# Kernel tuning notes

Hardware: AMD Instinct MI355X
Metric: run time of the kernel (lower is better)

Reference implementation:

```python
"""Hybrid chunk-causal streaming encoder block.

Inputs:  x (BATCH, SEQ, D_MODEL) float32; positions (BATCH, SEQ) int32 absolute stream frame indices.
Per layer l:
  h   = RMSNorm(x)
  cols = h @ W_in   (one combined input projection, columns partitioned among MLA, GLA and branch gates)
  y_A = multi-head latent attention (low-rank q / kv latents, decoupled rotary key), block-causal over CHUNK-frame chunks
  y_B = gated linear attention (low-rank data-dependent decay), chunk-level forward recurrence
  x   = x + W_out( sigmoid(c_A) * (y_A W_A) + sigmoid(c_B) * (y_B W_B) )
  x   = x + PEER(RMSNorm(x))   product-key retrieval over PEER_NKEYS**2 single-neuron experts
Output: RMSNorm_final(x), shape (BATCH, SEQ, D_MODEL).
"""
import jax
import jax.numpy as jnp
from jax import lax
import numpy as np

D_MODEL = 1024
BATCH = 2
SEQ = 8192
DEPTH = 1

CHUNK = 64
Q_BLOCK = 128
EPS = 1e-6
ROPE_THETA = 10000.0

MLA_HEADS = 8
MLA_Q_RANK = 384
MLA_KV_RANK = 256
MLA_NOPE = 64
MLA_ROPE = 32
MLA_V = 64

GLA_HEADS = 4
GLA_DK = 64
GLA_DV = 128
GLA_GATE_RANK = 16
GLA_TAU = 16.0

N_BRANCH = 2

PEER_HEADS = 8
PEER_NKEYS = 128
PEER_HALF = 128
PEER_TOPK = 16
PEER_BLOCK = 128
PEER_EXPERTS = PEER_NKEYS * PEER_NKEYS

IN_SIZES = (MLA_Q_RANK, MLA_KV_RANK, MLA_ROPE, GLA_HEADS * GLA_DK, GLA_HEADS * GLA_DK, GLA_HEADS * GLA_DV, GLA_GATE_RANK, GLA_HEADS * GLA_DV, N_BRANCH * D_MODEL)
IN_WIDTH = sum(IN_SIZES)


def _split_points():
    return [int(s) for s in np.cumsum(IN_SIZES)[:-1]]


def rms_norm(x, g):
    xf = x.astype(jnp.float32)
    y = xf * lax.rsqrt(jnp.mean(xf * xf, axis=-1, keepdims=True) + EPS)
    return (y * g.astype(jnp.float32)).astype(x.dtype)


def apply_rope(x, positions):
    half = x.shape[-1] // 2
    inv_freq = ROPE_THETA ** (-jnp.arange(half, dtype=jnp.float32) / half)
    ang = positions.astype(jnp.float32)[:, :, None, None] * inv_freq
    cos, sin = jnp.cos(ang), jnp.sin(ang)
    xf = x.astype(jnp.float32)
    x1, x2 = xf[..., :half], xf[..., half:]
    return jnp.concatenate([x1 * cos - x2 * sin, x2 * cos + x1 * sin], axis=-1).astype(x.dtype)


def mla_attention(q_lat, kv_lat, k_rope, positions, g_q, w_qb, g_kv, w_kvb):
    B, S, _ = q_lat.shape
    H = MLA_HEADS
    dqk = MLA_NOPE + MLA_ROPE
    q = (rms_norm(q_lat, g_q) @ w_qb).reshape(B, S, H, dqk)
    q = jnp.concatenate([q[..., :MLA_NOPE], apply_rope(q[..., MLA_NOPE:], positions)], axis=-1)
    kv = (rms_norm(kv_lat, g_kv) @ w_kvb).reshape(B, S, H, MLA_NOPE + MLA_V)
    k_nope, v = kv[..., :MLA_NOPE], kv[..., MLA_NOPE:]
    k_pe = apply_rope(k_rope[:, :, None, :], positions)
    k = jnp.concatenate([k_nope, jnp.broadcast_to(k_pe, (B, S, H, MLA_ROPE))], axis=-1)
    scale = dqk ** -0.5
    nb = S // Q_BLOCK
    qb = q.reshape(B, nb, Q_BLOCK, H, dqk).transpose(1, 0, 2, 3, 4)
    key_chunk = jnp.arange(S) // CHUNK

    def block(args):
        qi, i = args
        q_chunk = (i * Q_BLOCK + jnp.arange(Q_BLOCK)) // CHUNK
        s = jnp.einsum('bqhd,bkhd->bhqk', qi, k, preferred_element_type=jnp.float32) * scale
        mask = key_chunk[None, :] <= q_chunk[:, None]
        s = jnp.where(mask[None, None], s, -1e30)
        p = jax.nn.softmax(s, axis=-1)
        return jnp.einsum('bhqk,bkhd->bqhd', p.astype(v.dtype), v)

    out = lax.map(block, (qb, jnp.arange(nb)))
    return out.transpose(1, 0, 2, 3, 4).reshape(B, S, H * MLA_V)


def gla_mixer(q, k, v, gate_lr, out_gate, w_a2, b_a2, g_gn):
    B, S, _ = q.shape
    H, dk, dv = GLA_HEADS, GLA_DK, GLA_DV
    nc = S // CHUNK
    f32 = jnp.float32
    qc = q.astype(f32).reshape(B, nc, CHUNK, H, dk) * (dk ** -0.5)
    kc = k.astype(f32).reshape(B, nc, CHUNK, H, dk)
    vc = v.astype(f32).reshape(B, nc, CHUNK, H, dv)
    log_a = jax.nn.log_sigmoid((gate_lr @ w_a2 + b_a2).astype(f32)) / GLA_TAU
    log_a = log_a.reshape(B, nc, CHUNK, H, dk)
    cum = jnp.cumsum(log_a, axis=2)
    cum_last = cum[:, :, -1]
    k_dec = kc * jnp.exp(cum_last[:, :, None] - cum)
    d_state = jnp.einsum('bclhk,bclhv->bchkv', k_dec, vc)
    chunk_decay = jnp.exp(cum_last)

    def step(state, inp):
        dec, ds = inp
        new = dec[..., None] * state + ds
        return new, new

    s0 = jnp.zeros((B, H, dk, dv), f32)
    _, states = lax.scan(step, s0, (chunk_decay.transpose(1, 0, 2, 3), d_state.transpose(1, 0, 2, 3, 4)))
    o = jnp.einsum('bclhk,cbhkv->bclhv', qc, states)
    o = o * lax.rsqrt(jnp.mean(o * o, axis=-1, keepdims=True) + EPS) * g_gn.astype(f32)
    o = o.reshape(B, S, H * dv) * jax.nn.silu(out_gate.astype(f32))
    return o.astype(q.dtype)


def peer_ffn(h, w_q, sub_keys, u_tab, v_tab):
    B, S, D = h.shape
    T = B * S
    PH, K = PEER_HEADS, PEER_TOPK
    hf = h.reshape(T, D)
    q = (hf @ w_q).reshape(T, PH, 2, PEER_HALF)
    scores = jnp.einsum('thpd,hpnd->thpn', q, sub_keys, preferred_element_type=jnp.float32)
    s, idx = lax.top_k(scores, K)
    cand = (s[:, :, 0, :, None] + s[:, :, 1, None, :]).reshape(T, PH, K * K)
    cand_idx = (idx[:, :, 0, :, None] * PEER_NKEYS + idx[:, :, 1, None, :]).reshape(T, PH, K * K)
    best, pos = lax.top_k(cand, K)
    expert = jnp.take_along_axis(cand_idx, pos, axis=-1)
    gate = jax.nn.softmax(best, axis=-1)
    nb = T // PEER_BLOCK

    def block(args):
        xb, eb, gb = args
        u = jnp.take(u_tab, eb, axis=0)
        a = jax.nn.gelu(jnp.einsum('td,thkd->thk', xb, u, preferred_element_type=jnp.float32), approximate=False)
        c = (a * gb).astype(h.dtype)
        return jnp.einsum('thk,thkd->td', c, jnp.take(v_tab, eb, axis=0))

    y = lax.map(block, (hf.reshape(nb, PEER_BLOCK, D), expert.reshape(nb, PEER_BLOCK, PH, K), gate.reshape(nb, PEER_BLOCK, PH, K)))
    return y.reshape(B, S, D)


def setup_inputs(seed: int = 0) -> dict:
    key = jax.random.key(seed)
    ks = jax.random.split(key, 24)
    L, D = DEPTH, D_MODEL
    f32 = jnp.float32

    def nrm(k, shape, fan_in):
        return jax.random.normal(k, shape, f32) * (fan_in ** -0.5)

    def gain(k, shape):
        return 1.0 + 0.01 * jax.random.normal(k, shape, f32)

    x = jax.random.normal(ks[0], (BATCH, SEQ, D), f32)
    offset = jax.random.randint(ks[1], (BATCH, 1), 0, 4096, dtype=jnp.int32)
    positions = offset + jnp.arange(SEQ, dtype=jnp.int32)[None, :]
    return {
        'x': x,
        'positions': positions,
        'g_mix': gain(ks[2], (L, D)),
        'w_in': nrm(ks[3], (L, D, IN_WIDTH), D),
        'g_q_lat': gain(ks[4], (L, MLA_Q_RANK)),
        'w_qb': nrm(ks[5], (L, MLA_Q_RANK, MLA_HEADS * (MLA_NOPE + MLA_ROPE)), MLA_Q_RANK),
        'g_kv_lat': gain(ks[6], (L, MLA_KV_RANK)),
        'w_kvb': nrm(ks[7], (L, MLA_KV_RANK, MLA_HEADS * (MLA_NOPE + MLA_V)), MLA_KV_RANK),
        'w_a2': nrm(ks[8], (L, GLA_GATE_RANK, GLA_HEADS * GLA_DK), GLA_GATE_RANK),
        'b_a2': 0.1 * jax.random.normal(ks[9], (L, GLA_HEADS * GLA_DK), f32),
        'g_gla': gain(ks[10], (L, GLA_HEADS, GLA_DV)),
        'w_branch_a': nrm(ks[11], (L, MLA_HEADS * MLA_V, D), MLA_HEADS * MLA_V),
        'w_branch_b': nrm(ks[12], (L, GLA_HEADS * GLA_DV, D), GLA_HEADS * GLA_DV),
        'w_out': nrm(ks[13], (L, D, D), D),
        'g_ffn': gain(ks[14], (L, D)),
        'w_peer_q': nrm(ks[15], (L, D, PEER_HEADS * 2 * PEER_HALF), D),
        'peer_sub_keys': nrm(ks[16], (L, PEER_HEADS, 2, PEER_NKEYS, PEER_HALF), PEER_HALF),
        'peer_u': nrm(ks[17], (L, PEER_EXPERTS, D), D),
        'peer_v': nrm(ks[18], (L, PEER_EXPERTS, D), PEER_HEADS * PEER_TOPK),
        'g_final': gain(ks[19], (D,)),
    }


def reference(x, positions, g_mix, w_in, g_q_lat, w_qb, g_kv_lat, w_kvb, w_a2, b_a2, g_gla, w_branch_a, w_branch_b, w_out, g_ffn, w_peer_q, peer_sub_keys, peer_u, peer_v, g_final):
    B, S, D = x.shape
    pts = _split_points()
    for l in range(DEPTH):
        h = rms_norm(x, g_mix[l])
        proj = h @ w_in[l]
        q_lat, kv_lat, k_rope, gq, gk, gv, g_lr, g_out, br = jnp.split(proj, pts, axis=-1)
        y_a = mla_attention(q_lat, kv_lat, k_rope, positions, g_q_lat[l], w_qb[l], g_kv_lat[l], w_kvb[l])
        y_b = gla_mixer(gq, gk, gv, g_lr, g_out, w_a2[l], b_a2[l], g_gla[l])
        gates = jax.nn.sigmoid(br.astype(jnp.float32)).reshape(B, S, N_BRANCH, D)
        merged = gates[:, :, 0] * (y_a @ w_branch_a[l]) + gates[:, :, 1] * (y_b @ w_branch_b[l])
        x = x + merged.astype(x.dtype) @ w_out[l]
        x = x + peer_ffn(rms_norm(x, g_ffn[l]), w_peer_q[l], peer_sub_keys[l], peer_u[l], peer_v[l])
    return rms_norm(x, g_final)
```

## Files before the change

### kernel.hip

```cpp
#include <hip/hip_runtime.h>
#include <cstdio>
#include <cstdint>
#include <cstring>
#include <math.h>

#ifndef MK_N_LAUNCHES
#define MK_N_LAUNCHES 1
#endif
constexpr int N_PHASES = 13;

typedef unsigned short bf16_t;
constexpr int SEQ = 8192, DM = 1024, M_ = 16384, NCH = 128;
constexpr float EPS = 1e-6f;
constexpr int PB_LD = 2816, PA_LD = 1536;
constexpr int PB_BR = 0, PB_GOUT = 2048, PB_GQ = 2560;
constexpr int PA_GV = 0, PA_GK = 512, PA_QLAT = 768, PA_KVLAT = 1152, PA_KROPE = 1408, PA_GLR = 1440;
constexpr int NPROJ = 4352;
constexpr float CQ = 0.10206207261596577f * 1.4426950408889634f;

constexpr size_t MiB = 1u << 20;
constexpr size_t WS_CTL = 0, CTL_ZERO_BYTES = 256 * 1024;
constexpr size_t WS_SSQ = 1 * MiB, WS_SSKV = WS_SSQ + 65536, WS_SSX1 = WS_SSKV + 65536, WS_SS2 = WS_SSX1 + 65536, WS_C128 = WS_SS2 + 65536  , WS_CB = 136 * MiB  , WS_ZP = 56 * MiB  , WS_COS = 2 * MiB, WS_SIN = 3 * MiB;
constexpr size_t WS_DECAY = 1 * MiB + 512 * 1024;
constexpr size_t WS_WIN = 4 * MiB, WS_WQB = 13 * MiB, WS_WKVB = 14 * MiB, WS_WA = 15 * MiB, WS_WB = 16 * MiB, WS_WOUT = 17 * MiB, WS_WPQ = 19 * MiB, WS_KEYS = 23 * MiB;
// ... 3 lines not shown
constexpr size_t WS_END = 256 * MiB;

#define GAS __attribute__((address_space(1)))
#define LAS __attribute__((address_space(3)))
typedef float f32x4 __attribute__((ext_vector_type(4)));
typedef unsigned u32x4 __attribute__((ext_vector_type(4)));
typedef unsigned u32x2 __attribute__((ext_vector_type(2)));

__device__ __forceinline__ float bf2f(bf16_t h) { return __uint_as_float(((unsigned)h) << 16); }
__device__ __forceinline__ unsigned f2bf_u(float f) { unsigned u = __float_as_uint(f); return (u + 0x7fffu + ((u >> 16) & 1u)) >> 16; }
__device__ __forceinline__ bf16_t f2bf(float f) { return (bf16_t)f2bf_u(f); }
__device__ __forceinline__ unsigned pk2(float lo, float hi) { return f2bf_u(lo) | (f2bf_u(hi) << 16); }
__device__ __forceinline__ float wave_sum(float v) {
#pragma unroll
    for (int o = 1; o < 64; o <<= 1) v += __shfl_xor(v, o);
    return v;
}
__device__ __forceinline__ float sigmoidf_(float x) { return 1.f / (1.f + __expf(-x)); }

namespace pg8 {
#define PG8_LAS __attribute__((address_space(3)))
typedef short bf16x8 __attribute__((ext_vector_type(8)));
constexpr int BM = 256, BK = 64, HALF = 128, HTB = HALF * BK * 2, STAGE_BYTES = 8 * HTB, NXCD = 8, WGM = 8;
__host__ __device__ __forceinline__ int lds_byte(int r, int c) { const int st = (r >> 4) * 2 + (c >> 5), rr = r & 15, cc = c & 31, ob = rr * 64 + cc * 2; return st * 1024 + (ob ^ (((ob >> 9) & 1) << 5)); }
__host__ __device__ __forceinline__ void stage_rc(int b, int& R, int& C) { const int st = b / 1024, sb = b % 1024, swz = sb ^ (((sb >> 9) & 1) << 5); R = (st >> 1) * 16 + swz / 64; C = (st & 1) * 32 + (swz % 64) / 2; }
__host__ __device__ __forceinline__ int perm32(int rho) { const int n = rho >> 4, i = rho & 15; return 8 * (i >> 2) + 4 * n + (i & 3); }

struct Unit { int pm, pn, sub; const char* A; const char* B; };
struct Gemm { const bf16_t* A; const bf16_t* Bt; const bf16_t* A2; const bf16_t* Bt2; int lda, ldb, M, N, K, chain; };
struct StaticOrder {
    int nM, nN, nwg, G, c, chain; const char *A, *B, *A2, *B2; size_t tsA, tsB;
    __device__ __forceinline__ void init(const Gemm& g, int G_, int c_) { nM = g.M / BM; nN = g.N / BM; nwg = nM * nN; G = G_; c = c_; chain = g.chain; A = (const char*)g.A; B = (const char*)g.Bt; A2 = (const char*)g.A2; B2 = (const char*)g.Bt2;
        tsA = (size_t)BM * g.lda * 2; tsB = (size_t)BM * g.ldb * 2; }
    __device__ __forceinline__ bool next(int i, Unit& u) const {
        const int r = (chain == 2) ? (i >> 1) : i, sub = (chain == 2) ? (i & 1) : 0;
        const long L = (long)r * G + c; if (L >= nwg) return false;
        int wgid = (int)L; { const int q = nwg / NXCD, rr = nwg % NXCD, xcd = wgid % NXCD, off = wgid / NXCD; wgid = (xcd < rr ? xcd * (q + 1) : rr * (q + 1) + (xcd - rr) * q) + off; }
        const int nig = WGM * nN, gid = wgid / nig, fm = gid * WGM, gsz = (nM - fm) < WGM ? (nM - fm) : WGM;
        u.pm = fm + ((wgid % nig) % gsz); u.pn = (wgid % nig) / gsz; u.sub = sub;
        u.A = (sub ? A2 : A) + (size_t)u.pm * tsA; u.B = (sub ? B2 : B) + (size_t)u.pn * tsB; return true;
    }
};
__device__ __forceinline__ unsigned cvt_pk_bf16(float lo, float hi) { unsigned r; asm volatile("v_cvt_pk_bf16_f32 %0, %1, %2" : "=v"(r) : "v"(lo), "v"(hi)); return r; }

typedef f32x4 AccT[2][2][4][2];
template <class Epi, class Sched, bool ALIGN_EPI>
__device__ __forceinline__ void gemm_phase(PG8_LAS unsigned char* lds, const Gemm g, const Sched& S, const Epi& E) {
    const int tid = threadIdx.x, wid = __builtin_amdgcn_readfirstlane(tid >> 6), lane = tid & 63, wr = wid >> 2, wc = wid & 3, fr = lane & 15, fq = lane >> 4;
    const int K = g.K, nt = K / BK;
    unsigned voffA[2], voffB[2];
#pragma unroll
    for (int i = 0; i < 2; ++i) { int R, C; stage_rc(tid * 16 + i * 8192, R, C); const int Rb = Epi::PERM ? ((R & ~31) + perm32(R & 31)) : R;
        voffA[i] = (unsigned)(R * g.lda + C) * 2u; voffB[i] = (unsigned)(Rb * g.ldb + C) * 2u; }
    const size_t kstep = (size_t)(BK * 2);
    const size_t hsA = (size_t)HALF * g.lda * 2, hsB = (size_t)HALF * g.ldb * 2;
    const unsigned ldsw = (unsigned)wid * 1024u;
    const int aoff = lds_byte(wr * 64 + fr, fq * 8), boff = lds_byte(wc * 32 + fr, fq * 8);
#define PG8_SA(b, h) (((b) * 2 + (h)) * HTB)
#define PG8_SB(b, h) ((4 + (b) * 2 + (h)) * HTB)
#define PG8_STAGE(bufoff, gbase, voff) do { _Pragma("unroll") for (int _i = 0; _i < 2; ++_i) \
        __builtin_amdgcn_global_load_lds((const unsigned*)((const char*)(gbase) + (voff)[_i]), (PG8_LAS unsigned*)(lds + (bufoff) + ldsw + _i * 8192), 16, 0, 0); } while (0)
#define PG8_LDA(dst, b, h) do { _Pragma("unroll") for (int m = 0; m < 4; ++m) _Pragma("unroll") for (int k = 0; k < 2; ++k) dst[m][k] = *(const PG8_LAS bf16x8*)(lds + PG8_SA(b, h) + aoff + m * 2048 + k * 1024); } while (0)
#define PG8_LDB(dst, b, h) do { _Pragma("unroll") for (int n = 0; n < 2; ++n) _Pragma("unroll") for (int k = 0; k < 2; ++k) dst[n][k] = *(const PG8_LAS bf16x8*)(lds + PG8_SB(b, h) + boff + n * 2048 + k * 1024); } while (0)
#define PG8_MMA(ai, bj, At, Bt) do { __builtin_amdgcn_s_setprio(1); _Pragma("unroll") for (int m = 0; m < 4; ++m) _Pragma("unroll") for (int n = 0; n < 2; ++n) _Pragma("unroll") for (int k = 0; k < 2; ++k) \
        acc[ai][bj][m][n] = __builtin_amdgcn_mfma_f32_16x16x32_bf16(Bt[n][k], At[m][k], acc[ai][bj][m][n], 0, 0, 0); __builtin_amdgcn_s_setprio(0); } while (0)
#define PG8_WAIT_V(n) asm volatile("s_waitcnt vmcnt(" #n ")" ::: "memory")
#define PG8_WAIT_L(n) asm volatile("s_waitcnt lgkmcnt(" #n ")" ::: "memory")
// ... 311 lines not shown
    for (int t = 1; t + 1 < NT; t += 2) {
        HALF_STEP(pB0, pB1, mnB, alB, pA0, pA1, alA, t, 1, 0, 0);
        HALF_STEP(pA0, pA1, mnA, alA, pB0, pB1, alB, t + 1, 0, 1, 1);
    }
    const bool even = (NT & 1) == 0;
    if (even) { SBAR(); qkt<1>(pB0, pB1, K_lds, r32, hi, S.qr); SBAR(); }
    SLOAD_H(Knx, nxt.V, 0); SBAR();
#pragma unroll
    for (int d0 = 0; d0 < 6; ++d0) S.qr[d0] = load8(nxt.Q + (size_t)(wid * QBLK + r32) * QS + d0 * 16 + hi * 8);
    SBAR();
    finishSM(pA0, pA1, alA, l_reg, pa0, pa1, pa2, pa3); SBAR();
    pv_tile<0>(o, vb0, pa0, pa1, pa2, pa3);
    if (even) { MASKT(pB0, pB1, NT - 1); partialSM(pB0, pB1, m_reg, mnB, alB); __syncthreads(); RESC(alB);
        finishSM(pB0, pB1, alB, l_reg, pa0, pa1, pa2, pa3); SBAR(); pv_tile<1>(o, vb0, pa0, pa1, pa2, pa3); }
    SBAR(); SEAM_K0();
    if (hi == 0) li_l[r32] = l_reg; asm volatile("s_waitcnt lgkmcnt(0)" ::: "memory");
    float rli[16];
#pragma unroll
    for (int r = 0; r < 16; ++r) rli[r] = __builtin_amdgcn_rcpf(li_l[crow(r, hi)]);
    bf16_t* Ow = cur.O + (size_t)(wid * QBLK) * OS;
#pragma unroll
    for (int r = 0; r < 16; ++r) { const int orow = crow(r, hi);
#pragma unroll
        for (int d0 = 0; d0 < 2; ++d0) { const float v = o[d0][r] * rli[r];
            const float vn = __shfl_xor(v, 1);
            if ((r32 & 1) == 0) *(unsigned*)(Ow + (size_t)orow * OS + d0 * 32 + r32) = cvtpk(v, vn); } }
    __syncthreads();
#undef RESC
#undef KBASE
#undef MASKT
#undef SEAM_K0
#undef HALF_STEP
}
#undef ROWK
#undef ROWV
#undef VMW
#undef VMWN
#undef SLOAD_H
#undef SWRITE_HK
#undef SWRITE_HV
#undef SWRITE_H
#undef KSWZ
#undef SBAR
}

namespace gla {
typedef short bf16x8 __attribute__((ext_vector_type(8)));
typedef short s16x4 __attribute__((ext_vector_type(4)));
typedef float f32x16 __attribute__((ext_vector_type(16)));
template <int NCB> __device__ __forceinline__ int t_st(int k, int c) { const int kk = (k & ~0xC) | ((k & 4) << 1) | ((k & 8) >> 1); return ((kk >> 3) * NCB + (c >> 5)) * 512 + ((kk & 7) * 32 + (c & 31)) * 2; }
__device__ __forceinline__ int t_rd_base(int lane) { return ((lane & 3) << 3) | (((lane >> 2) & 3) << 6) | (((lane >> 4) & 1) << 5) | (((lane >> 5) & 1) << 8); }
template <int NCB> constexpr int t_rd_off(int d0, int ks, int half) { return d0 * 512 + ks * (NCB * 1024) + half * (NCB * 512); }
#define GLA_TRRD(dst, addr, off) asm volatile("ds_read_b64_tr_b16 %0, %1 offset:%2" : "=&v"(dst) : "v"(addr), "i"(off) : "memory")
__device__ __forceinline__ int crow(int r, int hi) { return (r & 3) + 8 * (r >> 2) + 4 * hi; }
}

#define XB_TMO      128
#define XB_XCNT(j)  (256  + 64 * (j))
#define XB_XSUB(j)  (1280 + 64 * (j))
#define XB_XGEN(j)  (2304 + 64 * (j))
#define XB_TOP      3328
#define XB_TOPGEN   3392
#define XCD_BAR_WORDS 3456
#define XB_SPIN_CAP (1u << 18)
__device__ __forceinline__ unsigned xb_ld(unsigned* p)              { return __hip_atomic_load(p, __ATOMIC_RELAXED, __HIP_MEMORY_SCOPE_AGENT); }
__device__ __forceinline__ unsigned xb_add(unsigned* p, unsigned v) { return __hip_atomic_fetch_add(p, v, __ATOMIC_RELAXED, __HIP_MEMORY_SCOPE_AGENT); }
// ... 40 lines not shown
            xb_add(&bar[XB_XGEN(b.x)], 1u);
            asm volatile("s_waitcnt vmcnt(0)" ::: "memory");
        } else {
            XB_SPIN(xb_ld(&bar[XB_XGEN(b.x)]) == gen, bar);
            __builtin_amdgcn_fence(__ATOMIC_ACQUIRE, "agent");
            asm volatile("s_waitcnt vmcnt(0)" ::: "memory");
        }
    }
    __syncthreads();
}

constexpr int NWAVES = 8;
constexpr int RING_BYTES = 131072, LDSCTL_OFF = RING_BYTES, MISC_OFF = LDSCTL_OFF + 320, LDS_BYTES = 147456;
constexpr int CW_BAR = 4096;
constexpr int CW_QCTR = 16384;

struct Args { const void* in[20]; float* out; unsigned char* ws; int ph_lo, ph_hi; };

__device__ __forceinline__ int win_srccol(int n) {
    if (n < 2048) return 2224 + n;
    if (n < 2560) return 1712 + (n - 2048);
    if (n < 2816) return 672 + (n - 2560);
    if (n < 3328) return 1184 + (n - 2816);
    if (n < 3584) return 928 + (n - 3328);
    if (n < 3968) return 0 + (n - 3584);
    if (n < 4224) return 384 + (n - 3968);
    if (n < 4256) return 640 + (n - 4224);
    if (n < 4272) return 1696 + (n - 4256);
    return -1;
}
__device__ __forceinline__ void transpose_item(const float* __restrict__ W, int K, int Nsrc, bf16_t* __restrict__ WT, int Nout, const float* __restrict__ kscale, bool winperm, float* scr, int item, int lane) {
    const int nblk = Nout / 32, kb = item / nblk, nb = item % nblk, k0 = 64 * kb, n0 = 32 * nb;
    const int n = n0 + (lane & 31); const int sc = winperm ? win_srccol(n) : n;
#pragma unroll 8
    for (int i = 0; i < 32; ++i) { const int kk = 2 * i + (lane >> 5); float v = 0.f; if (sc >= 0) { v = W[(size_t)(k0 + kk) * Nsrc + sc]; if (kscale) v *= kscale[k0 + kk]; } scr[kk * 33 + (lane & 31)] = v; }
    asm volatile("s_waitcnt lgkmcnt(0)" ::: "memory");
    const int c = lane & 7;
#pragma unroll
    for (int j = 0; j < 4; ++j) { const int nn = (lane >> 3) + 8 * j; const float* s = scr + (8 * c) * 33 + nn;
        u32x4 o; o.x = pk2(s[0 * 33], s[1 * 33]); o.y = pk2(s[2 * 33], s[3 * 33]); o.z = pk2(s[4 * 33], s[5 * 33]); o.w = pk2(s[6 * 33], s[7 * 33]);
        *(u32x4*)(WT + (size_t)(n0 + nn) * K + k0 + 8 * c) = o; }
    asm volatile("s_waitcnt lgkmcnt(0)" ::: "memory");
}

#define TOPK_INSERT(tv, ti, vv, ii) do { float v_ = (vv); int i_ = (ii); \
    _Pragma("unroll") for (int q_ = 0; q_ < 16; ++q_) { const bool gt_ = (v_ > tv[q_]) || (v_ == tv[q_] && i_ < ti[q_]); const float tv_ = tv[q_]; const int ti_ = ti[q_]; \
        tv[q_] = gt_ ? v_ : tv_; ti[q_] = gt_ ? i_ : ti_; v_ = gt_ ? tv_ : v_; i_ = gt_ ? ti_ : i_; } } while (0)

template <int OFFS> __device__ __forceinline__ void quant_rows2(const float* __restrict__ tab, const float* __restrict__ g, unsigned char* __restrict__ qt, float* __restrict__ sc, int row0, int lane) {
    f32x4 v[2][4];
#pragma unroll
    for (int rr = 0; rr < 2; ++rr)
#pragma unroll
        for (int j = 0; j < 4; ++j) v[rr][j] = *(const f32x4*)(tab + (size_t)(row0 + rr) * 1024 + 16 * lane + 4 * j);
#pragma unroll
    for (int rr = 0; rr < 2; ++rr) {
        float mx = 0.f;
#pragma unroll
        for (int j = 0; j < 4; ++j) { if (g) v[rr][j] = v[rr][j] * *(const f32x4*)(g + 16 * lane + 4 * j);
            mx = fmaxf(mx, fmaxf(fmaxf(fabsf(v[rr][j][0]), fabsf(v[rr][j][1])), fmaxf(fabsf(v[rr][j][2]), fabsf(v[rr][j][3])))); }
#pragma unroll
        for (int o = 1; o < 64; o <<= 1) mx = fmaxf(mx, __shfl_xor(mx, o));
        mx = fmaxf(mx, 1e-30f);
        const float inv = 127.f / mx;
        u32x4 w;
#pragma unroll
        for (int j = 0; j < 4; ++j) { unsigned b = 0;
#pragma unroll
// ... 25 lines not shown
    bf16_t* PROJB = (bf16_t*)(ws + WS_PROJB); bf16_t* PROJA = (bf16_t*)(ws + WS_PROJA); bf16_t* XN = (bf16_t*)(ws + WS_XN);
    bf16_t* Q = (bf16_t*)(ws + WS_Q); bf16_t* K = (bf16_t*)(ws + WS_K); bf16_t* KPE = (bf16_t*)(ws + WS_KPE); float* DST = out; bf16_t* V = (bf16_t*)((unsigned char*)out + 32 * MiB);
    bf16_t* YA = (bf16_t*)(ws + WS_YA); bf16_t* YB = (bf16_t*)(ws + WS_YB); bf16_t* MERGED = (bf16_t*)(ws + WS_MERGED); bf16_t* X1B = (bf16_t*)(ws + WS_X1B); bf16_t* QP = (bf16_t*)(ws + WS_QP);
    int* EIDX = (int*)(ws + WS_EIDX); float* EGATE = (float*)(ws + WS_EGATE); unsigned char* UT = ws + WS_UT; unsigned char* VT = ws + WS_VT; float* SU = (float*)(ws + WS_SU); float* SV = (float*)(ws + WS_SV); float* SS2 = (float*)(ws + WS_SS2); float* ZP = (float*)(ws + WS_ZP); float* CS = (float*)(ws + WS_C128); signed char* CQ = (signed char*)(ws + WS_CB);

    for (int u = tid; u < (LDS_BYTES - LDSCTL_OFF) / 4; u += NWAVES * 64) ((unsigned*)(lds + LDSCTL_OFF))[u] = 0u;
    __syncthreads();
    XcdBarrier bar; bar.bar = (unsigned*)(ws + WS_CTL) + CW_BAR; bar.x = 0; bar.st = nullptr;
    if (MK_N_LAUNCHES == 1) bar = xcd_barrier_post((unsigned*)(ws + WS_CTL) + CW_BAR, (volatile LAS unsigned*)(lds + MISC_OFF) + 8);
    const int ph_lo_ = args.ph_lo, ph_hi_ = args.ph_hi;
#define IN(k) (ph_lo_ <= (k) && (k) < ph_hi_)
#define SEAM(k) do { if (MK_N_LAUNCHES == 1) { if (IN(k) && IN((k) + 1)) xcd_barrier(bar); } } while (0)
    PG8_LAS unsigned char* ring = (PG8_LAS unsigned char*)lds;

    if (IN(0)) {
        for (int i = gtid; i < 4 * M_; i += NT) SSQ[i] = 0.f;
        float* scr = (float*)(lds + wave * 16384);
        constexpr int I_WIN = 16 * (NPROJ / 32), I_QB = 6 * 24, I_KVB = 4 * 32, I_A = 8 * 32, I_OUT = 16 * 32, I_PQ = 16 * 64;
        constexpr int NITEMS = I_WIN + I_QB + I_KVB + 2 * I_A + I_OUT + I_PQ;
        for (int it = gw; it < NITEMS; it += NGW) {
            int r = it;
            if (r < I_WIN) { transpose_item(w_in, 1024, 4272, WIN, NPROJ, nullptr, true, scr, r, lane); continue; } r -= I_WIN;
            if (r < I_QB) { transpose_item(w_qb, 384, 768, WQB, 768, g_q_lat, false, scr, r, lane); continue; } r -= I_QB;
            if (r < I_KVB) { transpose_item(w_kvb, 256, 1024, WKVB, 1024, g_kv_lat, false, scr, r, lane); continue; } r -= I_KVB;
            if (r < I_A) { transpose_item(w_branch_a, 512, 1024, WA, 1024, nullptr, false, scr, r, lane); continue; } r -= I_A;
            if (r < I_A) { transpose_item(w_branch_b, 512, 1024, WB, 1024, nullptr, false, scr, r, lane); continue; } r -= I_A;
            if (r < I_OUT) { transpose_item(w_out, 1024, 1024, WOUT, 1024, nullptr, false, scr, r, lane); continue; } r -= I_OUT;
            transpose_item(w_peer_q, 1024, 2048, WPQ, 2048, g_ffn, false, scr, r, lane);
        }
        for (int i = gtid; i < 16 * 128 * 128; i += NT) KEYS[i] = f2bf(sub_keys[i]);
        for (int i = gtid; i < M_ * 16; i += NT) { const int m = i >> 4, f = i & 15;
            const double inv = pow(10000.0, -(double)f / 16.0); const double ang = (double)positions[m] * inv;
            COS[i] = (float)cos(ang); SIN[i] = (float)sin(ang); }
        for (int row = gw; row < M_; row += NGW) {
            const f32x4* xr = (const f32x4*)(x + (size_t)row * DM); f32x4 v[4]; float ss = 0.f;
#pragma unroll
            for (int j = 0; j < 4; ++j) { v[j] = xr[lane + 64 * j]; ss += (v[j][0] * v[j][0] + v[j][1] * v[j][1]) + (v[j][2] * v[j][2] + v[j][3] * v[j][3]); }
            ss = wave_sum(ss); const float r = rsqrtf(ss * (1.f / DM) + EPS);
#pragma unroll
            for (int j = 0; j < 4; ++j) { const int c = 4 * (lane + 64 * j); const f32x4 gg = *(const f32x4*)(g_mix + c);
                u32x2 w; w.x = pk2(v[j][0] * r * gg[0], v[j][1] * r * gg[1]); w.y = pk2(v[j][2] * r * gg[2], v[j][3] * r * gg[3]);
                *(u32x2*)(XN + (size_t)row * DM + c) = w; }
        }
    }
    SEAM(0);
    if (MK_N_LAUNCHES == 1 && IN(0) && IN(1)) { if (tid == 0) { unsigned ord = 0; for (unsigned j = 0; j < 16; ++j) if (j < bar.x && xb_ld(&bar.bar[XB_XCNT(j)]) > 0u) ++ord; bar.st[3] = ord; } __syncthreads(); }
    if (IN(1)) {
        pg8::Gemm g{XN, WIN, nullptr, nullptr, DM, DM, M_, NPROJ, DM, 1}; pg8::StaticOrder S; S.init(g, G, (int)blockIdx.x);
        pg8::EpiProj E{PROJB, PROJA, SSQ, SSKV};
        pg8::gemm_phase<pg8::EpiProj, pg8::StaticOrder, true>(ring, g, S, E);
        { const int nwg_ = (M_ / 256) * (NPROJ / 256), rem_ = nwg_ % G, c_ = (int)blockIdx.x; const int nq_ = rem_ ? G - rem_ : G, qi_ = rem_ ? c_ - rem_ : c_;
          if (qi_ >= 0) for (int row = 2 * (qi_ * NWAVES + wave); row < 32768; row += 2 * nq_ * NWAVES) {
              if (row < 16384) quant_rows2<0>(peer_u, g_ffn, UT, SU, row, lane); else quant_rows2<0>(peer_v, nullptr, VT, SV, row - 16384, lane); } }
    }
    SEAM(1);
    if (IN(2)) {
        { pg8::Gemm g{PROJA + PA_QLAT, WQB, nullptr, nullptr, PA_LD, 384, M_, 768, 384, 1}; pg8::StaticOrder S; S.init(g, G, (int)blockIdx.x);
          pg8::EpiQ E{Q, SSQ, COS, SIN}; pg8::gemm_phase<pg8::EpiQ, pg8::StaticOrder, true>(ring, g, S, E); }
        { pg8::Gemm g{PROJA + PA_KVLAT, WKVB, nullptr, nullptr, PA_LD, 256, M_, 1024, 256, 1}; pg8::StaticOrder S; S.init(g, G, (int)blockIdx.x);
          pg8::EpiKV E{K, V, SSKV}; pg8::gemm_phase<pg8::EpiKV, pg8::StaticOrder, true>(ring, g, S, E); }
        for (int i = gtid; i < M_ * 32; i += NT) { const int m = i >> 5, j = i & 31; const bf16_t* kr = PROJA + (size_t)m * PA_LD + PA_KROPE; float o;
            if (j < 16) { const float x1 = bf2f(kr[j]), x2 = bf2f(kr[j + 16]); o = x1 * COS[m * 16 + j] - x2 * SIN[m * 16 + j]; }
            else { const int f = j - 16; const float x2 = bf2f(kr[j]), x1 = bf2f(kr[j - 16]); o = x2 * COS[m * 16 + f] + x1 * SIN[m * 16 + f]; }
            KPE[i] = f2bf(o); }
        __syncthreads();
        {
            const int r32 = lane & 31, hi5 = lane >> 5;
            unsigned char* gvt = lds; unsigned char* kdt = lds + 16384;
            const int tbase = (int)(uintptr_t)lds + gla::t_rd_base(lane);
            for (int unit = vcu; unit < 2 * NCH * 4; unit += G) {
                const int h = unit & 3, bc = unit >> 2, t0 = bc * 64;
                {
                    const int sr = tid >> 4, ch = tid & 15;
#pragma unroll
                    for (int rr = 0; rr < 2; ++rr) { const int row = sr + 32 * rr; const u32x4 v = *(const u32x4*)(PROJA + (size_t)(t0 + row) * PA_LD + PA_GV + h * 128 + ch * 8);
// ... 37 lines not shown
                    for (int r = 0; r < 16; ++r) dp[(size_t)gla::crow(r, hi5) * 128] = acc[r];
                }
                __syncthreads();
            }
        }
    }
    SEAM(2);
    if (IN(3)) {
        if (tid < 256) for (int i = vcu * 256 + tid; i < 65536; i += G * 256) {
            const int v = i & 127, k = (i >> 7) & 63, h = (i >> 13) & 3, b = i >> 15; float s = 0.f;
            float* dp = DST + (((size_t)b * NCH * 4 + h) * 64 + k) * 128 + v; const float* gp = DECAY + ((size_t)b * NCH * 4 + h) * 64 + k;
            float d[8], g[8], dn[8], gn[8];
#pragma unroll
            for (int j = 0; j < 8; ++j) { d[j] = dp[(size_t)j * 32768]; g[j] = gp[(size_t)j * 256]; }
            for (int c0 = 0; c0 < NCH; c0 += 8) {
                const int cn = (c0 + 8 < NCH) ? c0 + 8 : c0;
#pragma unroll
                for (int j = 0; j < 8; ++j) { dn[j] = dp[(size_t)(cn + j) * 32768]; gn[j] = gp[(size_t)(cn + j) * 256]; }
#pragma unroll
                for (int j = 0; j < 8; ++j) { s = g[j] * s + d[j]; d[j] = s; }
#pragma unroll
                for (int j = 0; j < 8; ++j) dp[(size_t)(c0 + j) * 32768] = d[j];
#pragma unroll
                for (int j = 0; j < 8; ++j) { d[j] = dn[j]; g[j] = gn[j]; } } }
        __syncthreads();
        {
            for (int pr = vcu; pr < 256; pr += G) {
                const int bh = pr >> 4, s16 = pr & 15, b = bh >> 3, h = bh & 7;
                att::BlockRef r0, r1;
                const bf16_t* Kh = K + (size_t)b * SEQ * att::KS + h * 96; const bf16_t* Vh = V + (size_t)b * SEQ * att::VS + h * 64;
                const int qb0 = 31 - s16, qb1 = s16;
                r0.Q = Q + ((size_t)b * SEQ + qb0 * 256) * att::QS + h * 96; r0.O = YA + ((size_t)b * SEQ + qb0 * 256) * att::OS + h * 64; r0.K = Kh; r0.KPE = KPE + (size_t)b * SEQ * 32; r0.V = Vh; r0.P0 = qb0 * 256;
                r1.Q = Q + ((size_t)b * SEQ + qb1 * 256) * att::QS + h * 96; r1.O = YA + ((size_t)b * SEQ + qb1 * 256) * att::OS + h * 64; r1.K = Kh; r1.KPE = KPE + (size_t)b * SEQ * 32; r1.V = Vh; r1.P0 = qb1 * 256;
                att::Seam S;
                att::attn_prime(r0, (char*)lds, S);
                att::attn_block(r0, r1, (char*)lds, S);
                att::attn_block(r1, r1, (char*)lds, S);
            }
        }
    }
    SEAM(3);
    if (IN(4)) {
        const int r32 = lane & 31, hi5 = lane >> 5;
        unsigned char* stt = lds; float* part = (float*)(lds + 16384);
        const int lt = wave >> 2, vt = wave & 3;
        const int bbase = (int)(uintptr_t)lds + gla::t_rd_base(lane) + vt * 512;
        for (int unit = vcu; unit < 2 * NCH * 4; unit += G) {
            const int h = unit & 3, bc = unit >> 2, t0 = bc * 64;
            {   const int sr = tid >> 4, ch = tid & 15; const float* sp = DST + ((size_t)bc * 4 + h) * 64 * 128;
#pragma unroll
                for (int rr = 0; rr < 2; ++rr) { const int row = sr + 32 * rr; const f32x4 a = *(const f32x4*)(sp + row * 128 + ch * 8), b = *(const f32x4*)(sp + row * 128 + ch * 8 + 4);
                    u32x4 w; w.x = pk2(a[0], a[1]); w.y = pk2(a[2], a[3]); w.z = pk2(b[0], b[1]); w.w = pk2(b[2], b[3]);
                    *(u32x4*)(stt + gla::t_st<4>(row, ch * 8)) = w; } }
            gla::bf16x8 qa[4];
            { const bf16_t* qrow = PROJB + (size_t)(t0 + lt * 32 + r32) * PB_LD + PB_GQ + h * 64 + hi5 * 8;
#pragma unroll
              for (int ks = 0; ks < 4; ++ks) qa[ks] = *(const gla::bf16x8*)(qrow + ks * 16); }
            __syncthreads();
            gla::f32x16 acc = {};
            { gla::s16x4 bl[4], bh[4];
#define GLA_KS(ks) do { GLA_TRRD(bl[ks], bbase, gla::t_rd_off<4>(0, ks, 0)); GLA_TRRD(bh[ks], bbase, gla::t_rd_off<4>(0, ks, 1)); } while (0)
              GLA_KS(0); GLA_KS(1); GLA_KS(2); GLA_KS(3);
#undef GLA_KS
              asm volatile("s_waitcnt lgkmcnt(0)" ::: "memory"); __builtin_amdgcn_sched_barrier(0);
#pragma unroll
              for (int ks = 0; ks < 4; ++ks) acc = __builtin_amdgcn_mfma_f32_32x32x16_bf16(qa[ks], (gla::bf16x8){bl[ks][0], bl[ks][1], bl[ks][2], bl[ks][3], bh[ks][0], bh[ks][1], bh[ks][2], bh[ks][3]}, acc, 0, 0, 0); }
            float rs[16];
#pragma unroll
            for (int r = 0; r < 16; ++r) { acc[r] *= 0.125f; float s2 = acc[r] * acc[r];
                s2 += __builtin_bit_cast(float, __builtin_amdgcn_update_dpp(0, __builtin_bit_cast(int, s2), 0x128, 0xf, 0xf, false));
                s2 += __builtin_bit_cast(float, __builtin_amdgcn_update_dpp(0, __builtin_bit_cast(int, s2), 0x124, 0xf, 0xf, false));
                s2 += __builtin_bit_cast(float, __builtin_amdgcn_update_dpp(0, __builtin_bit_cast(int, s2), 0x122, 0xf, 0xf, false));
                s2 += __builtin_bit_cast(float, __builtin_amdgcn_update_dpp(0, __builtin_bit_cast(int, s2), 0x121, 0xf, 0xf, false));
                s2 += __shfl_xor(s2, 16); rs[r] = s2; }
            if (r32 == 0) {
#pragma unroll
                for (int r = 0; r < 16; ++r) part[(lt * 32 + gla::crow(r, hi5)) * 4 + vt] = rs[r]; }
            __syncthreads();
#pragma unroll
            for (int r = 0; r < 16; ++r) { const int l = lt * 32 + gla::crow(r, hi5); const f32x4 pp = *(const f32x4*)(part + l * 4);
                const float rn = rsqrtf(((pp[0] + pp[1]) + (pp[2] + pp[3])) * (1.f / 128.f) + EPS);
                const int v = vt * 32 + r32; const float go = bf2f(PROJB[(size_t)(t0 + l) * PB_LD + PB_GOUT + h * 128 + v]);
                const float silu = go * __builtin_amdgcn_rcpf(1.f + __expf(-go));
                YB[(size_t)(t0 + l) * 512 + h * 128 + v] = f2bf(acc[r] * rn * g_gla[h * 128 + v] * silu); }
            __syncthreads();
        }
    }
    SEAM(4);
    if (IN(5)) {
        pg8::Gemm g{YA, WA, YB, WB, 512, 512, M_, 1024, 512, 2}; pg8::StaticOrder S; S.init(g, G, (int)blockIdx.x);
        pg8::EpiMerge E{PROJB, MERGED}; pg8::gemm_phase<pg8::EpiMerge, pg8::StaticOrder, true>(ring, g, S, E);
    }
    SEAM(5);
    if (IN(6)) {
        pg8::Gemm g{MERGED, WOUT, nullptr, nullptr, DM, DM, M_, 1024, DM, 1}; pg8::StaticOrder S; S.init(g, G, (int)blockIdx.x);
        pg8::EpiX1 E{x, out, X1B, SSX1}; pg8::gemm_phase<pg8::EpiX1, pg8::StaticOrder, false>(ring, g, S, E);
    }
    SEAM(6);
    if (IN(7)) {
        pg8::Gemm g{X1B, WPQ, nullptr, nullptr, DM, DM, M_, 2048, DM, 1}; pg8::StaticOrder S; S.init(g, G, (int)blockIdx.x);
        pg8::EpiQP E{QP, SSX1}; pg8::gemm_phase<pg8::EpiQP, pg8::StaticOrder, true>(ring, g, S, E);
    }
    SEAM(7);
    if (IN(8)) {
        typedef short bf16x8_t __attribute__((ext_vector_type(8)));
        typedef float f32x16_t __attribute__((ext_vector_type(16)));
        const int r32 = lane & 31, hi = lane >> 5;
#define P8_SORTABLE(f) ({ const unsigned b_ = __float_as_uint(f); b_ ^ ((unsigned)((int)b_ >> 31) | 0x80000000u); })
#define P8_UNSORT(u) ({ const unsigned u_ = (u); __uint_as_float(u_ ^ (~(unsigned)((int)u_ >> 31) | 0x80000000u)); })
#define P8_CE(a, b) do { const unsigned hi_ = (a) > (b) ? (a) : (b), lo_ = (a) > (b) ? (b) : (a); (a) = hi_; (b) = lo_; } while (0)
#define P8_SORT16(x) do { P8_CE(x[0], x[1]); P8_CE(x[3], x[2]); P8_CE(x[4], x[5]); P8_CE(x[7], x[6]); P8_CE(x[8], x[9]); P8_CE(x[11], x[10]); P8_CE(x[12], x[13]); P8_CE(x[15], x[14]); P8_CE(x[0], x[2]); P8_CE(x[1], x[3]); P8_CE(x[6], x[4]); P8_CE(x[7], x[5]); P8_CE(x[8], x[10]); P8_CE(x[9], x[11]); P8_CE(x[14], x[12]); P8_CE(x[15], x[13]); P8_CE(x[0], x[1]); P8_CE(x[2], x[3]); P8_CE(x[5], x[4]); P8_CE(x[7], x[6]); P8_CE(x[8], x[9]); P8_CE(x[10], x[11]); P8_CE(x[13], x[12]); P8_CE(x[15], x[14]); P8_CE(x[0], x[4]); P8_CE(x[1], x[5]); P8_CE(x[2], x[6]); P8_CE(x[3], x[7]); P8_CE(x[12], x[8]); P8_CE(x[13], x[9]); P8_CE(x[14], x[10]); P8_CE(x[15], x[11]); P8_CE(x[0], x[2]); P8_CE(x[1], x[3]); P8_CE(x[4], x[6]); P8_CE(x[5], x[7]); P8_CE(x[10], x[8]); P8_CE(x[11], x[9]); P8_CE(x[14], x[12]); P8_CE(x[15], x[13]); P8_CE(x[0], x[1]); P8_CE(x[2], x[3]); P8_CE(x[4], x[5]); P8_CE(x[6], x[7]); P8_CE(x[9], x[8]); P8_CE(x[11], x[10]); P8_CE(x[13], x[12]); P8_CE(x[15], x[14]); P8_CE(x[0], x[8]); P8_CE(x[1], x[9]); P8_CE(x[2], x[10]); P8_CE(x[3], x[11]); P8_CE(x[4], x[12]); P8_CE(x[5], x[13]); P8_CE(x[6], x[14]); P8_CE(x[7], x[15]); P8_CE(x[0], x[4]); P8_CE(x[1], x[5]); P8_CE(x[2], x[6]); P8_CE(x[3], x[7]); P8_CE(x[8], x[12]); P8_CE(x[9], x[13]); P8_CE(x[10], x[14]); P8_CE(x[11], x[15]); P8_CE(x[0], x[2]); P8_CE(x[1], x[3]); P8_CE(x[4], x[6]); P8_CE(x[5], x[7]); P8_CE(x[8], x[10]); P8_CE(x[9], x[11]); P8_CE(x[12], x[14]); P8_CE(x[13], x[15]); P8_CE(x[0], x[1]); P8_CE(x[2], x[3]); P8_CE(x[4], x[5]); P8_CE(x[6], x[7]); P8_CE(x[8], x[9]); P8_CE(x[10], x[11]); P8_CE(x[12], x[13]); P8_CE(x[14], x[15]); } while (0)
#define P8_MERGE16(A, B, O) do { _Pragma("unroll") for (int i_ = 0; i_ < 16; ++i_) O[i_] = (A)[i_] > (B)[15 - i_] ? (A)[i_] : (B)[15 - i_]; \
        _Pragma("unroll") for (int s_ = 8; s_ >= 1; s_ >>= 1) _Pragma("unroll") for (int i_ = 0; i_ < 16; ++i_) if ((i_ & s_) == 0) P8_CE(O[i_], O[i_ + s_]); } while (0)
#define P8_INSERT(t, v) do { unsigned v_ = (v); _Pragma("unroll") for (int q_ = 0; q_ < 16; ++q_) { const unsigned a_ = t[q_] > v_ ? t[q_] : v_; v_ = t[q_] > v_ ? v_ : t[q_]; t[q_] = a_; } } while (0)
        for (int item = vcu; item < 256; item += G) {
            const int h = item & 7, tr = item >> 3;
            for (int c = tid; c < 2 * 128 * 16; c += 512) { const int p = c >> 11, row = (c >> 4) & 127, ch = c & 15;
                const u32x4 v = *(const u32x4*)(KEYS + ((size_t)(h * 2 + p) * 128 + row) * 128 + ch * 8);
                *(u32x4*)(lds + p * 32768 + row * 256 + ((ch * 16) ^ ((row & 7) << 4))) = v; }
            __syncthreads();
#pragma unroll 1
            for (int step = 0; step < 2; ++step) {
                const int m = tr * 512 + wave * 64 + step * 32 + r32;
                unsigned top[2][16];
#pragma unroll
                for (int p = 0; p < 2; ++p) {
                    bf16x8_t qf[8];
#pragma unroll
                    for (int ks = 0; ks < 8; ++ks) qf[ks] = *(const bf16x8_t*)(QP + (size_t)m * 2048 + (h * 2 + p) * 128 + ks * 16 + hi * 8);
                    f32x16_t acc[4];
#pragma unroll
                    for (int kt = 0; kt < 4; ++kt) { acc[kt] = f32x16_t{};
                        const int row = kt * 32 + r32; const unsigned char* rb = lds + p * 32768 + row * 256;
#pragma unroll
                        for (int ks = 0; ks < 8; ++ks) { const bf16x8_t a = *(const bf16x8_t*)(rb + (((2 * ks + hi) * 16) ^ ((row & 7) << 4)));
                            acc[kt] = __builtin_amdgcn_mfma_f32_32x32x16_bf16(a, qf[ks], acc[kt], 0, 0, 0); } }
                    unsigned xs[4][16];
// ... 239 lines not shown
```

Before: 1.369 ms.

## Add DMA-based attention block, pair-mode PEER query GEMM fused with top-k, misc load batching

Swaps the MLA attention path to a new per-block routine that streams K/V tiles into LDS via global_load_lds, using triple and quad buffering and double-buffered softmax. The PEER query GEMM now uses a paired tile order over a virtual CU index, and the top-k retrieval phase is merged into the same phase, dropping one grid-wide seam. The weight transpose batches all global loads before the LDS writes, and the input RMSNorm handles two rows per wave to expose more loads in flight. These are several unrelated changes. The merged phase depends on each CU's own GEMM tiles covering the rows its top-k items read, which adds a correctness risk.

```diff
diff --git a/kernel.hip b/kernel.hip
--- a/kernel.hip
+++ b/kernel.hip
@@ -59,7 +59,9 @@
     int nM, nN, nwg, G, c, chain; const char *A, *B, *A2, *B2; size_t tsA, tsB;
     __device__ __forceinline__ void init(const Gemm& g, int G_, int c_) { nM = g.M / BM; nN = g.N / BM; nwg = nM * nN; G = G_; c = c_; chain = g.chain; A = (const char*)g.A; B = (const char*)g.Bt; A2 = (const char*)g.A2; B2 = (const char*)g.Bt2;
         tsA = (size_t)BM * g.lda * 2; tsB = (size_t)BM * g.ldb * 2; }
+    int pair_mode = 0;
     __device__ __forceinline__ bool next(int i, Unit& u) const {
+        if (pair_mode) { const int item = c + (i >> 1) * G; if (item >= nwg / 2) return false; u.pm = 2 * (item >> 3) + (i & 1); u.pn = item & 7; u.sub = 0; u.A = A + (size_t)u.pm * tsA; u.B = B + (size_t)u.pn * tsB; return true; }
         const int r = (chain == 2) ? (i >> 1) : i, sub = (chain == 2) ? (i & 1) : 0;
         const long L = (long)r * G + c; if (L >= nwg) return false;
         int wgid = (int)L; { const int q = nwg / NXCD, rr = nwg % NXCD, xcd = wgid % NXCD, off = wgid / NXCD; wgid = (xcd < rr ? xcd * (q + 1) : rr * (q + 1) + (xcd - rr) * q) + off; }
@@ -437,6 +439,87 @@
 #undef SEAM_K0
 #undef HALF_STEP
 }
+
+constexpr int D_V = 0, D_K = 4 * SHM_V, D_WS = D_K + 3 * SHM_K, D_BYTES = D_WS + NW * 64 * 4;
+__device__ __forceinline__ void qkt_rt(f32x16& p0, f32x16& p1, const char* Kslot, int r32, int hi, const bf16x8* qr) {
+    p0 = f32x16{}; p1 = f32x16{};
+#pragma unroll
+    for (int d0 = 0; d0 < 6; ++d0) { const char* a = Kslot + KSWZ(r32, (d0 * 16 + hi * 8) * 2);
+        bf16x8 b0 = *reinterpret_cast<const bf16x8*>(a);
+        bf16x8 b1 = *reinterpret_cast<const bf16x8*>(a + 32 * 256);
+        p0 = __builtin_amdgcn_mfma_f32_32x32x16_bf16(b0, qr[d0], p0, 0, 0, 0);
+        p1 = __builtin_amdgcn_mfma_f32_32x32x16_bf16(b1, qr[d0], p1, 0, 0, 0); }
+}
+__device__ __forceinline__ void attn_block_dma(const BlockRef& cur, char* lds) {
+    typedef __attribute__((address_space(3))) unsigned lds_u32;
+    const int tid = threadIdx.x, wid = __builtin_amdgcn_readfirstlane(tid >> 6), lane = tid & 63, r32 = lane & 31, hi = lane >> 5;
+    const int NT = (cur.P0 + QB - 1) / KVBLK + 1;
+    const int qlo = cur.P0 + wid * QBLK, qvis = qlo | 63;
+    float* ws = (float*)(lds + D_WS) + wid * 64; float* li_l = ws, * al_l = ws + 32;
+    float m_reg = -1e30f, l_reg = 0; f32x16 o[2] = {};
+    const int vb0 = (int)(uintptr_t)(lds + D_V) + v_rd_base(lane);
+    const bf16_t* ksrc[2]; int kstep[2];
+#pragma unroll
+    for (int j = 0; j < 2; ++j) { const int row = 4 * (2 * wid + j) + (lane >> 4), chunk = (lane & 15) ^ (row & 15);
+        if (chunk >= 8 && chunk < 12) { ksrc[j] = cur.KPE + (size_t)row * 32 + (chunk - 8) * 8; kstep[j] = KVBLK * 32; }
+        else { ksrc[j] = cur.K + (size_t)row * KS + (chunk < 8 ? chunk * 8 : 0); kstep[j] = KVBLK * KS; } }
+    const bf16_t* vsrc; { const int kk = wid * 8 + ((lane & 31) >> 2), k = (kk & ~0xC) | ((kk & 4) << 1) | ((kk & 8) >> 1); vsrc = cur.V + (size_t)k * VS + (lane >> 5) * 32 + (lane & 3) * 8; }
+#define DMA_TILE(t) do { const int ks_ = (t) % 3, vs_ = (t) & 3; \
+        __builtin_amdgcn_global_load_lds((const unsigned*)(ksrc[0] + (size_t)(t) * kstep[0]), (lds_u32*)(lds + D_K + ks_ * SHM_K + (2 * wid) * 1024), 16, 0, 0); \
+        __builtin_amdgcn_global_load_lds((const unsigned*)(ksrc[1] + (size_t)(t) * kstep[1]), (lds_u32*)(lds + D_K + ks_ * SHM_K + (2 * wid + 1) * 1024), 16, 0, 0); \
+        __builtin_amdgcn_global_load_lds((const unsigned*)(vsrc + (size_t)(t) * KVBLK * VS), (lds_u32*)(lds + D_V + vs_ * SHM_V + wid * 1024), 16, 0, 0); } while (0)
+#define WAITV(n) asm volatile("s_waitcnt vmcnt(" #n ")" ::: "memory")
+#define BAR() do { asm volatile("s_waitcnt lgkmcnt(0)" ::: "memory"); __builtin_amdgcn_s_barrier(); asm volatile("" ::: "memory"); SBAR(); } while (0)
+#define RESC(a) do { if (__any((a) < 1.f)) { if (hi == 0) al_l[r32] = (a); asm volatile("s_waitcnt lgkmcnt(0)" ::: "memory");              \
+                     for (int d_ = 0; d_ < 2; ++d_) for (int r = 0; r < 16; ++r) o[d_][r] *= al_l[crow(r, hi)]; } } while (0)
+#define MASKT(P0_, P1_, t) do { if (__builtin_amdgcn_readfirstlane((int)((t) * KVBLK > qvis))) { const float NEG_ = -__builtin_inff(); _Pragma("unroll") for (int r = 0; r < 16; ++r) { P0_[r] = NEG_; P1_[r] = NEG_; } asm volatile("" : "+v"(P0_), "+v"(P1_)); } } while (0)
+    bf16x8 qr[6];
+#pragma unroll
+    for (int d0 = 0; d0 < 6; ++d0) qr[d0] = load8(cur.Q + (size_t)(wid * QBLK + r32) * QS + d0 * 16 + hi * 8);
+    asm volatile("s_waitcnt vmcnt(0)" ::: "memory");
+    DMA_TILE(0); DMA_TILE(1);
+    WAITV(3); BAR();
+    f32x16 pA0, pA1, pB0, pB1; float mnA, mnB, alA, alB; bf16x8 pa0, pa1, pa2, pa3;
+    DMA_TILE(2);
+    qkt_rt(pA0, pA1, lds + D_K, r32, hi, qr);
+    MASKT(pA0, pA1, 0); partialSM(pA0, pA1, m_reg, mnA, alA);
+    WAITV(3); BAR();
+#define STEP(PX0, PX1, mnX, alX, PY0, PY1, alY, t) do { \
+        if ((t) + 2 < NT) DMA_TILE((t) + 2); \
+        SBAR(); qkt_rt(PX0, PX1, lds + D_K + ((t) % 3) * SHM_K, r32, hi, qr); \
+        finishSM(PY0, PY1, alY, l_reg, pa0, pa1, pa2, pa3); SBAR(); \
+        pv_tile<0>(o, vb0 + (((t) - 1) & 3) * SHM_V, pa0, pa1, pa2, pa3); MASKT(PX0, PX1, (t)); partialSM(PX0, PX1, m_reg, mnX, alX); \
+        if ((t) + 2 < NT) { WAITV(3); } else { WAITV(0); } BAR(); \
+        RESC(alX); } while (0)
+    for (int t = 1; t + 1 < NT; t += 2) {
+        STEP(pB0, pB1, mnB, alB, pA0, pA1, alA, t);
+        STEP(pA0, pA1, mnA, alA, pB0, pB1, alB, t + 1);
+    }
+    SBAR(); qkt_rt(pB0, pB1, lds + D_K + ((NT - 1) % 3) * SHM_K, r32, hi, qr);
+    finishSM(pA0, pA1, alA, l_reg, pa0, pa1, pa2, pa3); SBAR();
+    pv_tile<0>(o, vb0 + ((NT - 2) & 3) * SHM_V, pa0, pa1, pa2, pa3);
+    MASKT(pB0, pB1, NT - 1); partialSM(pB0, pB1, m_reg, mnB, alB); RESC(alB);
+    finishSM(pB0, pB1, alB, l_reg, pa0, pa1, pa2, pa3); SBAR(); pv_tile<0>(o, vb0 + ((NT - 1) & 3) * SHM_V, pa0, pa1, pa2, pa3);
+    if (hi == 0) li_l[r32] = l_reg; asm volatile("s_waitcnt lgkmcnt(0)" ::: "memory");
+    float rli[16];
+#pragma unroll
+    for (int r = 0; r < 16; ++r) rli[r] = __builtin_amdgcn_rcpf(li_l[crow(r, hi)]);
+    bf16_t* Ow = cur.O + (size_t)(wid * QBLK) * OS;
+#pragma unroll
+    for (int r = 0; r < 16; ++r) { const int orow = crow(r, hi);
+#pragma unroll
+        for (int d0 = 0; d0 < 2; ++d0) { const float v = o[d0][r] * rli[r];
+            const float vn = __shfl_xor(v, 1);
+            if ((r32 & 1) == 0) *(unsigned*)(Ow + (size_t)orow * OS + d0 * 32 + r32) = cvtpk(v, vn); } }
+    asm volatile("s_waitcnt vmcnt(0)" ::: "memory");
+    __syncthreads();
+#undef DMA_TILE
+#undef WAITV
+#undef BAR
+#undef RESC
+#undef MASKT
+#undef STEP
+}
 #undef ROWK
 #undef ROWV
 #undef VMW
@@ -543,8 +626,11 @@
 __device__ __forceinline__ void transpose_item(const float* __restrict__ W, int K, int Nsrc, bf16_t* __restrict__ WT, int Nout, const float* __restrict__ kscale, bool winperm, float* scr, int item, int lane) {
     const int nblk = Nout / 32, kb = item / nblk, nb = item % nblk, k0 = 64 * kb, n0 = 32 * nb;
     const int n = n0 + (lane & 31); const int sc = winperm ? win_srccol(n) : n;
-#pragma unroll 8
-    for (int i = 0; i < 32; ++i) { const int kk = 2 * i + (lane >> 5); float v = 0.f; if (sc >= 0) { v = W[(size_t)(k0 + kk) * Nsrc + sc]; if (kscale) v *= kscale[k0 + kk]; } scr[kk * 33 + (lane & 31)] = v; }
+    float tv[32];
+#pragma unroll
+    for (int i = 0; i < 32; ++i) { const int kk = 2 * i + (lane >> 5); tv[i] = (sc >= 0) ? W[(size_t)(k0 + kk) * Nsrc + sc] : 0.f; }
+#pragma unroll
+    for (int i = 0; i < 32; ++i) { const int kk = 2 * i + (lane >> 5); float v = tv[i]; if (kscale) v *= kscale[k0 + kk]; scr[kk * 33 + (lane & 31)] = v; }
     asm volatile("s_waitcnt lgkmcnt(0)" ::: "memory");
     const int c = lane & 7;
 #pragma unroll
@@ -636,15 +722,21 @@
         for (int i = gtid; i < M_ * 16; i += NT) { const int m = i >> 4, f = i & 15;
             const double inv = pow(10000.0, -(double)f / 16.0); const double ang = (double)positions[m] * inv;
             COS[i] = (float)cos(ang); SIN[i] = (float)sin(ang); }
-        for (int row = gw; row < M_; row += NGW) {
-            const f32x4* xr = (const f32x4*)(x + (size_t)row * DM); f32x4 v[4]; float ss = 0.f;
-#pragma unroll
-            for (int j = 0; j < 4; ++j) { v[j] = xr[lane + 64 * j]; ss += (v[j][0] * v[j][0] + v[j][1] * v[j][1]) + (v[j][2] * v[j][2] + v[j][3] * v[j][3]); }
-            ss = wave_sum(ss); const float r = rsqrtf(ss * (1.f / DM) + EPS);
-#pragma unroll
-            for (int j = 0; j < 4; ++j) { const int c = 4 * (lane + 64 * j); const f32x4 gg = *(const f32x4*)(g_mix + c);
-                u32x2 w; w.x = pk2(v[j][0] * r * gg[0], v[j][1] * r * gg[1]); w.y = pk2(v[j][2] * r * gg[2], v[j][3] * r * gg[3]);
-                *(u32x2*)(XN + (size_t)row * DM + c) = w; }
+        for (int row = gw * 2; row < M_; row += NGW * 2) {
+            f32x4 v[2][4];
+#pragma unroll
+            for (int rr = 0; rr < 2; ++rr)
+#pragma unroll
+                for (int j = 0; j < 4; ++j) v[rr][j] = ((const f32x4*)(x + (size_t)(row + rr) * DM))[lane + 64 * j];
+#pragma unroll
+            for (int rr = 0; rr < 2; ++rr) { float ss = 0.f;
+#pragma unroll
+                for (int j = 0; j < 4; ++j) ss += (v[rr][j][0] * v[rr][j][0] + v[rr][j][1] * v[rr][j][1]) + (v[rr][j][2] * v[rr][j][2] + v[rr][j][3] * v[rr][j][3]);
+                ss = wave_sum(ss); const float r = rsqrtf(ss * (1.f / DM) + EPS);
+#pragma unroll
+                for (int j = 0; j < 4; ++j) { const int c = 4 * (lane + 64 * j); const f32x4 gg = *(const f32x4*)(g_mix + c);
+                    u32x2 w; w.x = pk2(v[rr][j][0] * r * gg[0], v[rr][j][1] * r * gg[1]); w.y = pk2(v[rr][j][2] * r * gg[2], v[rr][j][3] * r * gg[3]);
+                    *(u32x2*)(XN + (size_t)(row + rr) * DM + c) = w; } }
         }
     }
     SEAM(0);
@@ -748,10 +840,8 @@
                 const int qb0 = 31 - s16, qb1 = s16;
                 r0.Q = Q + ((size_t)b * SEQ + qb0 * 256) * att::QS + h * 96; r0.O = YA + ((size_t)b * SEQ + qb0 * 256) * att::OS + h * 64; r0.K = Kh; r0.KPE = KPE + (size_t)b * SEQ * 32; r0.V = Vh; r0.P0 = qb0 * 256;
                 r1.Q = Q + ((size_t)b * SEQ + qb1 * 256) * att::QS + h * 96; r1.O = YA + ((size_t)b * SEQ + qb1 * 256) * att::OS + h * 64; r1.K = Kh; r1.KPE = KPE + (size_t)b * SEQ * 32; r1.V = Vh; r1.P0 = qb1 * 256;
-                att::Seam S;
-                att::attn_prime(r0, (char*)lds, S);
-                att::attn_block(r0, r1, (char*)lds, S);
-                att::attn_block(r1, r1, (char*)lds, S);
+                att::attn_block_dma(r0, (char*)lds);
+                att::attn_block_dma(r1, (char*)lds);
             }
         }
     }
@@ -814,11 +904,11 @@
     }
     SEAM(6);
     if (IN(7)) {
-        pg8::Gemm g{X1B, WPQ, nullptr, nullptr, DM, DM, M_, 2048, DM, 1}; pg8::StaticOrder S; S.init(g, G, (int)blockIdx.x);
+        pg8::Gemm g{X1B, WPQ, nullptr, nullptr, DM, DM, M_, 2048, DM, 1}; pg8::StaticOrder S; S.init(g, G, vcu); S.pair_mode = 1;
         pg8::EpiQP E{QP, SSX1}; pg8::gemm_phase<pg8::EpiQP, pg8::StaticOrder, true>(ring, g, S, E);
-    }
-    SEAM(7);
-    if (IN(8)) {
+        asm volatile("s_waitcnt vmcnt(0)" ::: "memory"); __syncthreads();
+    }
+    if (IN(7)) {
         typedef short bf16x8_t __attribute__((ext_vector_type(8)));
         typedef float f32x16_t __attribute__((ext_vector_type(16)));
         const int r32 = lane & 31, hi = lane >> 5;
```

Result: faster. 1.305 ms (-4.7%).
